# Performance work log

Measured on AMD Instinct MI355X. Metric: run time of the kernel, lower is better.

Reference implementation:

```python
import math
import jax
import jax.numpy as jnp
from jax import lax


D_MODEL = 1024
BATCH = 16
SEQ = 4096
DEPTH = 2

N_EVEN = (DEPTH + 1) // 2
N_ODD = DEPTH // 2
N_DIR = 2
EPS = 1e-6
CONV_W = 4

SSD_WIDTH = D_MODEL
SSD_HEADDIM = 64
SSD_HEADS = SSD_WIDTH // SSD_HEADDIM
SSD_GROUPS = 4
SSD_HPG = SSD_HEADS // SSD_GROUPS
SSD_STATE = 128
SSD_XBC = SSD_WIDTH + 2 * SSD_GROUPS * SSD_STATE
SSD_CHUNK = 64

LRU_WIDTH = D_MODEL
LRU_BLOCKS = 16
LRU_BLOCK = LRU_WIDTH // LRU_BLOCKS
LRU_C = 8.0

CONV_CH = SSD_XBC + LRU_WIDTH
EVEN_IN = CONV_CH + SSD_WIDTH + LRU_WIDTH + N_DIR * SSD_HEADS
EVEN_MIX = SSD_WIDTH + LRU_WIDTH

HGRN_WIDTH = D_MODEL
HGRN_HEADDIM = 128
HGRN_HEADS = HGRN_WIDTH // HGRN_HEADDIM
HGRN_CHUNK = 32
HGRN_SCALE = HGRN_HEADDIM ** -0.5
ODD_IN = 5 * HGRN_WIDTH

D_FF = 4 * D_MODEL


def rmsnorm(u, g):
    uf = u.astype(jnp.float32)
    uf = uf * lax.rsqrt(jnp.mean(uf * uf, axis=-1, keepdims=True) + EPS)
    return (uf * g.astype(jnp.float32)).astype(u.dtype)


def centred_conv(u, w, b):
    s_ = u.shape[1]
    pad_l = (CONV_W - 1) // 2
    up = jnp.pad(u, ((0, 0), (pad_l, CONV_W - 1 - pad_l), (0, 0)))
    out = b
    for k in range(CONV_W):
        out = out + up[:, k:k + s_] * w[k]
    return out


def dir_stack(u_f, u_b):
    return jnp.stack([u_f, jnp.flip(u_b, axis=1)], axis=0)


def two_dir(u):
    return dir_stack(u, u)


def merge_dir(y):
    return y[0] + jnp.flip(y[1], axis=1)


def linear_scan(a, b):
    def step(h, ab):
        h = ab[0] * h + ab[1]
        return h, h
    h0 = jnp.zeros_like(a[:, :, 0])
    _, h = lax.scan(step, h0, (jnp.moveaxis(a, 2, 0), jnp.moveaxis(b, 2, 0)))
    return jnp.moveaxis(h, 0, 2)


def ssd_chunked(x, dt, a, bm, cm):
    r_, b_, s_ = x.shape[:3]
    n_chunks = s_ // SSD_CHUNK

    def chunks(u):
        u = u.reshape(r_, b_, n_chunks, SSD_CHUNK, *u.shape[3:])
        return jnp.moveaxis(u, 2, 0)

    xdt = (x * dt[..., None]).reshape(r_, b_, s_, SSD_GROUPS, SSD_HPG, SSD_HEADDIM)
    da = (dt * a[:, None, None, :]).reshape(r_, b_, s_, SSD_GROUPS, SSD_HPG)
    mask = jnp.tril(jnp.ones((SSD_CHUNK, SSD_CHUNK), dtype=bool))[:, :, None, None]

    def step(state, inp):
        xc, dac, bc, cc = inp
        cum = jnp.cumsum(dac, axis=2)
        seg = cum[:, :, :, None] - cum[:, :, None, :]
        decay = jnp.exp(jnp.where(mask, seg, -jnp.inf))
        cb = jnp.einsum('rbtgn,rbsgn->rbtsg', cc, bc)
        y_in = jnp.einsum('rbtsg,rbtsge,rbsgep->rbtgep', cb, decay, xc)
        y_st = jnp.einsum('rbtgn,rbgepn->rbtgep', cc, state) * jnp.exp(cum)[..., None]
        last = cum[:, :, -1]
        w_s = jnp.exp(last[:, :, None] - cum)
        state = state * jnp.exp(last)[..., None, None] + jnp.einsum(
            'rbsgn,rbsge,rbsgep->rbgepn', bc, w_s, xc)
        return state, y_in + y_st

    state0 = jnp.zeros((r_, b_, SSD_GROUPS, SSD_HPG, SSD_HEADDIM, SSD_STATE), jnp.float32)
    _, y = lax.scan(step, state0, (chunks(xdt), chunks(da), chunks(bm), chunks(cm)))
    return jnp.moveaxis(y, 0, 2).reshape(r_, b_, s_, SSD_HEADS, SSD_HEADDIM)


def gla_chunked(q, k, v, log_f):
    r_, b_, s_ = q.shape[:3]
    n_chunks = s_ // HGRN_CHUNK

    def chunks(u):
        u = u.reshape(r_, b_, n_chunks, HGRN_CHUNK, *u.shape[3:])
        return jnp.moveaxis(u, 2, 0)

    mask = jnp.tril(jnp.ones((HGRN_CHUNK, HGRN_CHUNK), dtype=bool))

    def step(state, inp):
        qc, kc, vc, gc = inp
        bcum = jnp.cumsum(gc, axis=2)
        q_t = qc * jnp.exp(bcum)
        k_t = kc * jnp.exp(-bcum)
        att = jnp.where(mask, jnp.einsum('rbthk,rbshk->rbhts', q_t, k_t), 0.0)
        y = jnp.einsum('rbhts,rbshv->rbthv', att, vc) + jnp.einsum(
            'rbthk,rbhkv->rbthv', q_t, state)
        last = bcum[:, :, -1]
        state = state * jnp.exp(last)[..., None] + jnp.einsum(
            'rbshk,rbshv->rbhkv', kc * jnp.exp(last[:, :, None] - bcum), vc)
        return state, y

    state0 = jnp.zeros((r_, b_, HGRN_HEADS, HGRN_HEADDIM, HGRN_HEADDIM), jnp.float32)
    _, y = lax.scan(step, state0, (chunks(q), chunks(k), chunks(v), chunks(log_f)))
    return jnp.moveaxis(y, 0, 2).reshape(r_, b_, s_, HGRN_HEADS, HGRN_HEADDIM)


def mamba2_mixer(xbc, z, dt_raw, a_log, dt_bias, d_skip, norm_w):
    f32 = jnp.float32
    b_, s_, _ = xbc.shape
    xbc = xbc.astype(f32)
    xs = xbc[..., :SSD_WIDTH].reshape(b_, s_, SSD_HEADS, SSD_HEADDIM)
    bm = xbc[..., SSD_WIDTH:SSD_WIDTH + SSD_GROUPS * SSD_STATE].reshape(b_, s_, SSD_GROUPS, SSD_STATE)
    cm = xbc[..., SSD_WIDTH + SSD_GROUPS * SSD_STATE:].reshape(b_, s_, SSD_GROUPS, SSD_STATE)
    dt = jax.nn.softplus(dt_raw.astype(f32) + dt_bias.astype(f32))
    dtd = dir_stack(dt[:, :, 0], dt[:, :, 1])
    a = -jnp.exp(a_log.astype(f32))
    y = merge_dir(ssd_chunked(two_dir(xs), dtd, a, two_dir(bm), two_dir(cm)))
    y = (y + d_skip.astype(f32)[:, None] * xs).reshape(b_, s_, SSD_WIDTH)
    u = (y * jax.nn.silu(z.astype(f32))).reshape(b_, s_, SSD_GROUPS, SSD_WIDTH // SSD_GROUPS)
    u = u * lax.rsqrt(jnp.mean(u * u, axis=-1, keepdims=True) + EPS)
    return u.reshape(b_, s_, SSD_WIDTH) * norm_w.astype(f32)


def rglru_mixer(u, gate, w_a, b_a, w_x, b_x, lam):
    f32 = jnp.float32
    b_, s_, _ = u.shape
    ud = two_dir(u.astype(f32))
    ub = ud.reshape(N_DIR, b_, s_, LRU_BLOCKS, LRU_BLOCK)
    r_gate = jax.nn.sigmoid(jnp.einsum('rbsnc,rncd->rbsnd', ub, w_a.astype(f32)).reshape(
        N_DIR, b_, s_, LRU_WIDTH) + b_a.astype(f32)[:, None, None])
    i_gate = jax.nn.sigmoid(jnp.einsum('rbsnc,rncd->rbsnd', ub, w_x.astype(f32)).reshape(
        N_DIR, b_, s_, LRU_WIDTH) + b_x.astype(f32)[:, None, None])
    log_a = -LRU_C * r_gate * jax.nn.softplus(-lam.astype(f32))[:, None, None]
    inp = jnp.sqrt(-jnp.expm1(2.0 * log_a)) * (i_gate * ud)
    h = merge_dir(linear_scan(jnp.exp(log_a), inp))
    return h * jax.nn.gelu(gate.astype(f32))


def hgrn2_mixer(q, f_raw, inp, gate, lb, norm_w):
    f32 = jnp.float32
    b_, s_, _ = q.shape
    f_raw = f_raw.astype(f32)
    lb = lb.astype(f32)
    log_f = jnp.logaddexp(jnp.log(lb), jnp.log1p(-lb) + jax.nn.log_sigmoid(f_raw))
    k = (1.0 - lb) * jax.nn.sigmoid(-f_raw)

    def heads(u):
        return u.reshape(N_DIR, b_, s_, HGRN_HEADS, HGRN_HEADDIM)

    qd = heads(two_dir(q.astype(f32) * HGRN_SCALE))
    kd = heads(dir_stack(k[:, :, 0], k[:, :, 1]))
    gd = heads(dir_stack(log_f[:, :, 0], log_f[:, :, 1]))
    vd = heads(two_dir(inp.astype(f32)))
    o = merge_dir(gla_chunked(qd, kd, vd, gd))
    o = o * lax.rsqrt(jnp.mean(o * o, axis=-1, keepdims=True) + EPS)
    o = o * norm_w.astype(f32).reshape(HGRN_HEADS, HGRN_HEADDIM)
    return o.reshape(b_, s_, HGRN_WIDTH) * jax.nn.silu(gate.astype(f32))


def setup_inputs(seed: int = 0) -> dict:
    key = jax.random.key(seed)
    ks = jax.random.split(key, 24)
    f32 = jnp.float32

    def nrm(k, shape, scale):
        return jax.random.normal(k, shape, f32) * scale

    x = nrm(ks[0], (BATCH, SEQ, D_MODEL), 1.0)
    even_w_in = nrm(ks[1], (N_EVEN, D_MODEL, EVEN_IN), D_MODEL ** -0.5)
    even_conv_w = nrm(ks[2], (N_EVEN, CONV_W, CONV_CH), CONV_W ** -0.5)
    even_conv_b = nrm(ks[3], (N_EVEN, CONV_CH), 0.01)
    ssd_a_log = jnp.log(jax.random.uniform(ks[4], (N_EVEN, N_DIR, SSD_HEADS), f32, 1.0, 16.0))
    dt0 = jnp.exp(jax.random.uniform(ks[5], (N_EVEN, N_DIR, SSD_HEADS), f32,
                                     math.log(1e-3), math.log(1e-1)))
    ssd_dt_bias = dt0 + jnp.log(-jnp.expm1(-dt0))
    ssd_d = 1.0 + nrm(ks[6], (N_EVEN, SSD_HEADS), 0.1)
    ssd_norm_w = 1.0 + nrm(ks[7], (N_EVEN, SSD_WIDTH), 0.1)
    lru_w_a = nrm(ks[8], (N_EVEN, N_DIR, LRU_BLOCKS, LRU_BLOCK, LRU_BLOCK), LRU_BLOCK ** -0.5)
    lru_b_a = nrm(ks[9], (N_EVEN, N_DIR, LRU_WIDTH), 0.01)
    lru_w_x = nrm(ks[10], (N_EVEN, N_DIR, LRU_BLOCKS, LRU_BLOCK, LRU_BLOCK), LRU_BLOCK ** -0.5)
    lru_b_x = nrm(ks[11], (N_EVEN, N_DIR, LRU_WIDTH), 0.01)
    a0 = jax.random.uniform(ks[12], (N_EVEN, N_DIR, LRU_WIDTH), f32, 0.9, 0.999)
    p0 = a0 ** (1.0 / LRU_C)
    lru_lambda = jnp.log(p0) - jnp.log1p(-p0)
    even_w_out = nrm(ks[13], (N_EVEN, EVEN_MIX, D_MODEL), EVEN_MIX ** -0.5)
    odd_w_in = nrm(ks[14], (N_ODD, D_MODEL, ODD_IN), D_MODEL ** -0.5)
    hgrn_lb_logits = nrm(ks[15], (DEPTH, HGRN_WIDTH), 0.1)
    hgrn_norm_w = 1.0 + nrm(ks[16], (N_ODD, HGRN_WIDTH), 0.1)
    odd_w_out = nrm(ks[17], (N_ODD, HGRN_WIDTH, D_MODEL), HGRN_WIDTH ** -0.5)
    norm_mix = 1.0 + nrm(ks[18], (DEPTH, D_MODEL), 0.1)
    norm_mlp = 1.0 + nrm(ks[19], (DEPTH, D_MODEL), 0.1)
    mlp_w1 = nrm(ks[20], (DEPTH, D_MODEL, D_FF), D_MODEL ** -0.5)
    mlp_w2 = nrm(ks[21], (DEPTH, D_FF, D_MODEL), D_FF ** -0.5)
    norm_final = 1.0 + nrm(ks[22], (D_MODEL,), 0.1)
    return {'x': x, 'even_w_in': even_w_in, 'even_conv_w': even_conv_w,
            'even_conv_b': even_conv_b, 'ssd_a_log': ssd_a_log, 'ssd_dt_bias': ssd_dt_bias,
            'ssd_d': ssd_d, 'ssd_norm_w': ssd_norm_w, 'lru_w_a': lru_w_a, 'lru_b_a': lru_b_a,
            'lru_w_x': lru_w_x, 'lru_b_x': lru_b_x, 'lru_lambda': lru_lambda,
            'even_w_out': even_w_out, 'odd_w_in': odd_w_in, 'hgrn_lb_logits': hgrn_lb_logits,
            'hgrn_norm_w': hgrn_norm_w, 'odd_w_out': odd_w_out, 'norm_mix': norm_mix,
            'norm_mlp': norm_mlp, 'mlp_w1': mlp_w1, 'mlp_w2': mlp_w2, 'norm_final': norm_final}


def reference(x, even_w_in, even_conv_w, even_conv_b, ssd_a_log, ssd_dt_bias, ssd_d,
              ssd_norm_w, lru_w_a, lru_b_a, lru_w_x, lru_b_x, lru_lambda, even_w_out,
              odd_w_in, hgrn_lb_logits, hgrn_norm_w, odd_w_out, norm_mix, norm_mlp,
              mlp_w1, mlp_w2, norm_final):
    b_, s_, _ = x.shape
    p_lb = jax.nn.softmax(hgrn_lb_logits.astype(jnp.float32), axis=0)
    lb_all = jnp.cumsum(p_lb, axis=0) - p_lb[0]
    for l in range(DEPTH):
        h = rmsnorm(x, norm_mix[l])
        if l % 2 == 0:
            j = l // 2
            proj = h @ even_w_in[j]
# ... rest of the reference not shown
```

## Files before the change

kernel.hip:

```cpp
#include <hip/hip_runtime.h>
#include <hip/hip_cooperative_groups.h>
#include <cstdio>
namespace cg = cooperative_groups;

#ifndef GEMM_STAGGER
#define GEMM_STAGGER 0
#endif
#ifndef TR_GATHER
#define TR_GATHER 0
#endif
#define LAS __attribute__((address_space(3)))
typedef unsigned short u16;
typedef short bf16x8 __attribute__((ext_vector_type(8)));
typedef float f32x4 __attribute__((ext_vector_type(4)));
typedef float f32x2 __attribute__((ext_vector_type(2)));
typedef unsigned u32x4 __attribute__((ext_vector_type(4)));
typedef unsigned u32x2 __attribute__((ext_vector_type(2)));

constexpr int NTOK = 65536, DM = 1024, SEQ = 4096;
constexpr int PLD = 5120;
constexpr int LDS_BYTES = 131072 + 16;
constexpr float EPS = 1e-6f;

constexpr size_t WS_WIN0 = 0;
// ... 214 lines not shown
#undef PG8_BAR
#undef PG8_SCHED
}
}

__device__ __forceinline__ void transpose_job(const float* W, int K, int N, int Npad, u16* dst, const float* gain, u16* tile) {
    const int tid = threadIdx.x, kt = K / 64, ntiles = (Npad / 64) * kt;
    for (int t0 = blockIdx.x; t0 < ntiles; t0 += 2 * gridDim.x) {
        __syncthreads();
        f32x4 v[2][2]; float gk[2][2];
#pragma unroll
        for (int tt = 0; tt < 2; ++tt) { const int t = t0 + tt * gridDim.x; const bool ok = t < ntiles; const int k0 = ok ? (t % kt) * 64 : 0, n0 = ok ? (t / kt) * 64 : 0;
#pragma unroll
            for (int i = 0; i < 2; ++i) { const int k = (tid >> 4) + 32 * i, n = n0 + (tid & 15) * 4;
                v[tt][i] = (f32x4){0.f, 0.f, 0.f, 0.f}; if (ok && n < N) v[tt][i] = *(const f32x4*)(W + (size_t)(k0 + k) * N + n);
                gk[tt][i] = gain ? gain[k0 + k] : 1.0f; } }
#pragma unroll
        for (int tt = 0; tt < 2; ++tt)
#pragma unroll
            for (int i = 0; i < 2; ++i) { const int k = (tid >> 4) + 32 * i, n4 = (tid & 15) * 4;
#pragma unroll
                for (int j = 0; j < 4; ++j) tile[tt * 64 * 72 + (n4 + j) * 72 + k] = f2bf(v[tt][i][j] * gk[tt][i]); }
        __syncthreads();
#pragma unroll
        for (int tt = 0; tt < 2; ++tt) { const int t = t0 + tt * gridDim.x;
            if (t < ntiles) { const int k0 = (t % kt) * 64, n0 = (t / kt) * 64; const int n = tid >> 3, k8 = (tid & 7) * 8;
                const u32x4 w = *(const u32x4*)(tile + tt * 64 * 72 + n * 72 + k8); *(u32x4*)(dst + (size_t)(n0 + n) * K + k0 + k8) = w; } }
    }
}
__device__ __forceinline__ void prep_phase(const Args& A, unsigned char* smem) {
    u16* tile = (u16*)smem; unsigned char* ws = A.ws;
    transpose_job(A.in[1], 1024, 5152, 5376, (u16*)(ws + WS_WIN0), A.in[18], tile);
    transpose_job(A.in[13], 2048, 1024, 1024, (u16*)(ws + WS_WOUT0), nullptr, tile);
    transpose_job(A.in[20], 1024, 4096, 4096, (u16*)(ws + WS_WUP0), A.in[19], tile);
    transpose_job(A.in[20] + (size_t)1024 * 4096, 1024, 4096, 4096, (u16*)(ws + WS_WUP1), A.in[19] + 1024, tile);
    transpose_job(A.in[21], 4096, 1024, 1024, (u16*)(ws + WS_WDN0), nullptr, tile);
    transpose_job(A.in[21] + (size_t)4096 * 1024, 4096, 1024, 1024, (u16*)(ws + WS_WDN1), nullptr, tile);
    transpose_job(A.in[14], 1024, 5120, 5120, (u16*)(ws + WS_WIN1), A.in[18] + 1024, tile);
    transpose_job(A.in[17], 1024, 1024, 1024, (u16*)(ws + WS_WOUT1), nullptr, tile);
    const int tid = threadIdx.x, lane = tid & 63, wave = tid >> 6;
    float* ss = (float*)(ws + WS_SS); u16* xb = (u16*)(ws + WS_XB); const float* x = A.in[0];
    const int stride = gridDim.x * 8;
    for (int row0 = blockIdx.x * 8 + wave; row0 < NTOK; row0 += 2 * stride) {
        f32x4 v[2][4]; float s2[2] = {0.f, 0.f};
#pragma unroll
        for (int rr = 0; rr < 2; ++rr) { const int row = (row0 + rr * stride < NTOK) ? row0 + rr * stride : row0;
#pragma unroll
            for (int i = 0; i < 4; ++i) v[rr][i] = *(const f32x4*)(x + (size_t)row * DM + lane * 4 + 256 * i); }
#pragma unroll
        for (int rr = 0; rr < 2; ++rr) { const int row = (row0 + rr * stride < NTOK) ? row0 + rr * stride : row0;
#pragma unroll
            for (int i = 0; i < 4; ++i) { const size_t o = (size_t)row * DM + lane * 4 + 256 * i; const f32x4 q = v[rr][i];
                s2[rr] += q[0] * q[0] + q[1] * q[1] + q[2] * q[2] + q[3] * q[3]; u32x2 w; w.x = pk2(q[0], q[1]); w.y = pk2(q[2], q[3]); *(u32x2*)(xb + o) = w; } }
#pragma unroll
        for (int d = 1; d < 64; d <<= 1) { s2[0] += __shfl_xor(s2[0], d); s2[1] += __shfl_xor(s2[1], d); }
        if (lane == 0) { ss[row0] = s2[0]; if (row0 + stride < NTOK) ss[row0 + stride] = s2[1]; }
    }
}

typedef short v4i16_t __attribute__((ext_vector_type(4)));
__device__ __forceinline__ v4i16_t lds_tr(const u16* p) { return __builtin_amdgcn_ds_read_tr16_b64_v4i16((LAS v4i16_t*)p); }
__device__ __forceinline__ bf16x8 tr_frag(const u16* base, int pitch, int k0, int x0, int lane) {
#if TR_GATHER
    const u16* a = base + (k0 + 8 * (lane >> 4)) * pitch + x0 + (lane & 15);
    bf16x8 r;
#pragma unroll
    for (int e = 0; e < 8; ++e) r[e] = (short)a[e * pitch];
    return r;
#else
    const int g = lane >> 4, q = (lane & 15) >> 2, p = lane & 3;
    const u16* a = base + (k0 + 8 * g + q) * pitch + x0 + 4 * p;
    const v4i16_t lo = lds_tr(a), hi = lds_tr(a + 4 * pitch);
    return (bf16x8){lo[0], lo[1], lo[2], lo[3], hi[0], hi[1], hi[2], hi[3]};
#endif
}
__device__ __forceinline__ void ssd_phase(const Args& A, unsigned char* smem, const bool dry) {
    u16* Cb = (u16*)smem;
    u16* Bb = Cb + 64 * 136;
    u16* Sb = Bb + 64 * 136;
    u16* Xb0 = Sb + 64 * 136;
    u16* XWb = Xb0 + 2 * 64 * 72;
    u16* Mb = XWb + 64 * 72;
    float* yb = (float*)(Mb + 64 * 72);
    float* cw = yb + 64 * 68;
    float* cumv = cw; float* dtv = cumv + 64; float* wv = dtv + 64; float* ecv = wv + 64; float* etot = ecv + 64;
    const int tid = threadIdx.x, lane = tid & 63, wave = tid >> 6;
    u16* proj = (u16*)(A.ws + WS_PROJ); u16* tmp1 = (u16*)A.out; const float* dtraw = (const float*)(A.ws + WS_DT);
    const float* conv_w = A.in[2]; const float* conv_b = A.in[3];
    const int it = wave & 3, hh = wave >> 2, r16 = lane & 15, q4 = lane >> 4;
    for (int u = blockIdx.x; u < 256; u += gridDim.x) {
        const int b = u >> 4, h = u & 15, g = h >> 2;
        __syncthreads();
        const float Dh = A.in[6][h];
        for (int dir = 0; dir < 2; ++dir) {
            const float a_neg = -__expf(A.in[4][dir * 16 + h]); const float dtb = A.in[5][dir * 16 + h];
            f32x4 Sacc[4];
#pragma unroll
            for (int j = 0; j < 4; ++j) Sacc[j] = (f32x4){0.f, 0.f, 0.f, 0.f};
            __syncthreads();
            for (int e = tid; e < 64 * 136 / 2; e += 512) ((unsigned*)Sb)[e] = 0u;
            u32x4 pre[5]; float dpre = 0.f;
#define SSD_ISSUE(BT) do { \
    _Pragma("unroll") for (int k = 0; k < 5; ++k) { const int it_ = tid + 512 * k; const int o_ = it_ % 40, i_ = it_ / 40; \
        const int t_ = dir ? (SEQ - 1 - ((BT) * 64 + i_)) : ((BT) * 64 + i_); \
        const int col_ = o_ < 8 ? 64 * h + 8 * o_ : (o_ < 24 ? 1024 + 128 * g + 8 * (o_ - 8) : 1536 + 128 * g + 8 * (o_ - 24)); \
        pre[k] = *(const u32x4*)(proj + (size_t)(b * SEQ + t_) * PLD + col_); } \
    if (tid < 64) { const int t_ = dir ? (SEQ - 1 - ((BT) * 64 + tid)) : ((BT) * 64 + tid); dpre = dtraw[(size_t)(b * SEQ + t_) * 32 + dir * 16 + h]; } } while (0)
            SSD_ISSUE(0);
            for (int bt = 0; bt < 64; ++bt) {
                u16* Xb = Xb0 + (bt & 1) * (64 * 72);
#pragma unroll
                for (int k = 0; k < 5; ++k) { const int it_ = tid + 512 * k; const int o = it_ % 40, i = it_ / 40;
                    if (o < 8) *(u32x4*)(Xb + i * 72 + 8 * o) = pre[k];
                    else if (o < 24) *(u32x4*)(Bb + i * 136 + 8 * (o - 8)) = pre[k];
                    else *(u32x4*)(Cb + i * 136 + 8 * (o - 24)) = pre[k]; }
                if (tid < 64) {
                    const float v = dpre + dtb; const float dt = v > 20.f ? v : log1pf(__expf(v));
                    float c = dt * a_neg;
#pragma unroll
                    for (int d = 1; d < 64; d <<= 1) { const float tv = __shfl_up(c, d); if (lane >= d) c += tv; }
                    const float tot = __shfl(c, 63);
                    cumv[lane] = c; dtv[lane] = dt; wv[lane] = dt * __expf(tot - c); ecv[lane] = __expf(c); if (lane == 0) etot[0] = __expf(tot); }
                if (bt + 1 < 64) { SSD_ISSUE(bt + 1); }
                __syncthreads();
                { const int j = tid >> 3, p8 = (tid & 7) * 8; float f[8]; unpack8(*(const u32x4*)(Xb + j * 72 + p8), f); const float w = wv[j];
#pragma unroll
                    for (int e = 0; e < 8; ++e) f[e] *= w;
                    *(u32x4*)(XWb + j * 72 + p8) = pack8(f); }
                f32x4 yst[2];
                {
                    bf16x8 cf[4], bfr[2][4], sf[2][4];
#pragma unroll
                    for (int ks = 0; ks < 4; ++ks) cf[ks] = *(const bf16x8*)(Cb + (16 * it + r16) * 136 + 32 * ks + 8 * q4);
#pragma unroll
                    for (int jj = 0; jj < 2; ++jj)
#pragma unroll
                        for (int ks = 0; ks < 4; ++ks) bfr[jj][ks] = *(const bf16x8*)(Bb + (16 * (2 * hh + jj) + r16) * 136 + 32 * ks + 8 * q4);
#pragma unroll
                    for (int pp = 0; pp < 2; ++pp)
#pragma unroll
                        for (int ks = 0; ks < 4; ++ks) sf[pp][ks] = *(const bf16x8*)(Sb + (16 * (2 * hh + pp) + r16) * 136 + 32 * ks + 8 * q4);
                    const int i = 16 * it + r16; const float ci = cumv[i];
                    f32x4 cj[2], dj[2];
#pragma unroll
                    for (int jj = 0; jj < 2; ++jj) { cj[jj] = *(const f32x4*)(cumv + 16 * (2 * hh + jj) + 4 * q4); dj[jj] = *(const f32x4*)(dtv + 16 * (2 * hh + jj) + 4 * q4); }
                    __builtin_amdgcn_sched_barrier(0);
                    f32x4 gacc[2];
#pragma unroll
                    for (int jj = 0; jj < 2; ++jj) { gacc[jj] = (f32x4){0.f, 0.f, 0.f, 0.f};
#pragma unroll
                        for (int ks = 0; ks < 4; ++ks) gacc[jj] = __builtin_amdgcn_mfma_f32_16x16x32_bf16(bfr[jj][ks], cf[ks], gacc[jj], 0, 0, 0); }
#pragma unroll
                    for (int pp = 0; pp < 2; ++pp) { yst[pp] = (f32x4){0.f, 0.f, 0.f, 0.f};
#pragma unroll
                        for (int ks = 0; ks < 4; ++ks) yst[pp] = __builtin_amdgcn_mfma_f32_16x16x32_bf16(sf[pp][ks], cf[ks], yst[pp], 0, 0, 0); }
#pragma unroll
                    for (int jj = 0; jj < 2; ++jj) { const int jt = 2 * hh + jj; float m[4];
#pragma unroll
                        for (int r = 0; r < 4; ++r) { const int j = 16 * jt + 4 * q4 + r; m[r] = (j <= i) ? gacc[jj][r] * __expf(ci - cj[jj][r]) * dj[jj][r] : 0.f; }
                        u32x2 outw; outw.x = pk2(m[0], m[1]); outw.y = pk2(m[2], m[3]);
                        *(u32x2*)(Mb + (16 * it + r16) * 72 + 16 * jt + 4 * q4) = outw; }
                }
                __syncthreads();
                {
                    bf16x8 mf[2], xf[2][2], af[2], xwf[4][2];
#pragma unroll
                    for (int ks = 0; ks < 2; ++ks) mf[ks] = *(const bf16x8*)(Mb + (16 * it + r16) * 72 + 32 * ks + 8 * q4);
#pragma unroll
                    for (int pp = 0; pp < 2; ++pp)
#pragma unroll
                        for (int ks = 0; ks < 2; ++ks) xf[pp][ks] = tr_frag(Xb, 72, 32 * ks, 16 * (2 * hh + pp), lane);
#pragma unroll
                    for (int ks = 0; ks < 2; ++ks) af[ks] = tr_frag(Bb, 136, 32 * ks, 16 * wave, lane);
#pragma unroll
                    for (int pt = 0; pt < 4; ++pt)
#pragma unroll
                        for (int ks = 0; ks < 2; ++ks) xwf[pt][ks] = tr_frag(XWb, 72, 32 * ks, 16 * pt, lane);
                    const float ec1 = ecv[16 * it + r16]; const float et = etot[0];
                    __builtin_amdgcn_sched_barrier(0);
#pragma unroll
                    for (int pt = 0; pt < 4; ++pt) Sacc[pt] = Sacc[pt] * et;
                    f32x4 yin[2];
#pragma unroll
                    for (int pp = 0; pp < 2; ++pp) { yin[pp] = (f32x4){0.f, 0.f, 0.f, 0.f};
#pragma unroll
                        for (int ks = 0; ks < 2; ++ks) yin[pp] = __builtin_amdgcn_mfma_f32_16x16x32_bf16(xf[pp][ks], mf[ks], yin[pp], 0, 0, 0); }
#pragma unroll
                    for (int pt = 0; pt < 4; ++pt)
#pragma unroll
                        for (int ks = 0; ks < 2; ++ks) Sacc[pt] = __builtin_amdgcn_mfma_f32_16x16x32_bf16(af[ks], xwf[pt][ks], Sacc[pt], 0, 0, 0);
#pragma unroll
                    for (int pp = 0; pp < 2; ++pp) { const int pt = 2 * hh + pp;
                        *(f32x4*)(yb + (16 * it + r16) * 68 + 16 * pt + 4 * q4) = yin[pp] + yst[pp] * ec1; }
#pragma unroll
                    for (int pt = 0; pt < 4; ++pt) { u32x2 w; w.x = pk2(Sacc[pt][0], Sacc[pt][1]); w.y = pk2(Sacc[pt][2], Sacc[pt][3]);
                        *(u32x2*)(Sb + (16 * pt + r16) * 136 + 16 * wave + 4 * q4) = w; }
                }
                __syncthreads();
                { const int i = tid >> 3, p8 = (tid & 7) * 8; const int t = dir ? (SEQ - 1 - (bt * 64 + i)) : (bt * 64 + i); const size_t tok = (size_t)(b * SEQ + t);
                    float y[8];
#pragma unroll
                    for (int j = 0; j < 8; ++j) y[j] = yb[i * 68 + p8 + j];
                    if (dir == 0) {
                        { float xf[8]; unpack8(*(const u32x4*)(Xb + i * 72 + p8), xf);
#pragma unroll
                        for (int j = 0; j < 8; ++j) y[j] += Dh * xf[j]; }
                        if (!dry) *(u32x4*)(tmp1 + tok * 1024 + 64 * h + p8) = pack8(y);
                    } else {
                        float yf[8], z[8]; unpack8(*(const u32x4*)(tmp1 + tok * 1024 + 64 * h + p8), yf);
                        u16* zp = proj + tok * PLD + 3072 + 64 * h + p8; unpack8(*(const u32x4*)zp, z);
#pragma unroll
                        for (int j = 0; j < 8; ++j) y[j] = (y[j] + yf[j]) * siluf_(z[j]);
                        if (!dry) *(u32x4*)zp = pack8(y);
                    } }
            }
        }
    }
}

__device__ __forceinline__ void lru_phase(const Args& A, unsigned char* smem, const bool dry) {
    u16* wT = (u16*)smem;
    u16* ub = wT + 2 * 64 * 72;
    float* aL = (float*)(ub + 128 * 72);
    float* bL = aL + 128 * 64;
    float* segP = bL + 128 * 64; float* segH = segP + 512;
    float* hcar = segH + 512;
    const int tid = threadIdx.x, lane = tid & 63, wave = tid >> 6;
    u16* proj = (u16*)(A.ws + WS_PROJ); u16* tmp2 = (u16*)(A.ws + WS_TMP2);
    const int si = tid >> 3, c8 = (tid & 7) * 8, r16 = lane & 15, q4 = lane >> 4;
    for (int u = blockIdx.x; u < 256; u += gridDim.x) {
        const int b = u >> 4, nb = u & 15;
        for (int dir = 0; dir < 2; ++dir) {
            __syncthreads();
            for (int e = tid; e < 8192; e += 512) { const int gate = e >> 12, c = (e >> 6) & 63, d = e & 63;
                const float v = (gate ? A.in[10] : A.in[8])[(size_t)((dir * 16 + nb) * 64 + c) * 64 + d]; wT[(gate * 64 + d) * 72 + c] = f2bf(v); }
            if (tid < 64) hcar[tid] = 0.f;
            float ba[4], bx[4], sp[4];
#pragma unroll
            for (int dt = 0; dt < 4; ++dt) { const int ch = dir * 1024 + 64 * nb + 16 * dt + r16; ba[dt] = A.in[9][ch]; bx[dt] = A.in[11][ch];
                const float ml = -A.in[12][ch]; sp[dt] = ml > 20.f ? ml : log1pf(__expf(ml)); }
            u32x4 lpre[2];
#define LRU_ISSUE(BT) do { _Pragma("unroll") for (int k = 0; k < 2; ++k) { const int i_ = si + 64 * k; const int t_ = dir ? (SEQ - 1 - ((BT) * 128 + i_)) : ((BT) * 128 + i_); \
        lpre[k] = *(const u32x4*)(proj + (size_t)(b * SEQ + t_) * PLD + 2048 + 64 * nb + c8); } } while (0)
            LRU_ISSUE(0);
            for (int bt = 0; bt < 32; ++bt) {
                *(u32x4*)(ub + si * 72 + c8) = lpre[0]; *(u32x4*)(ub + (si + 64) * 72 + c8) = lpre[1];
                if (bt + 1 < 32) { LRU_ISSUE(bt + 1); }
                u16 hfr[16], ggr[16];
#pragma unroll
                for (int ii = 0; ii < 16; ++ii) { hfr[ii] = 0; ggr[ii] = 0; }
                if (dir) {
#pragma unroll
                    for (int ii = 0; ii < 16; ++ii) { const int i = 16 * wave + ii; const size_t tok = (size_t)(b * SEQ + (SEQ - 1 - (bt * 128 + i)));
                        hfr[ii] = tmp2[tok * 1024 + 64 * nb + lane]; ggr[ii] = proj[tok * PLD + 4096 + 64 * nb + lane]; } }
                __syncthreads();
                { bf16x8 Af[2];
#pragma unroll
                    for (int ks = 0; ks < 2; ++ks) Af[ks] = *(const bf16x8*)(ub + (16 * wave + r16) * 72 + ks * 32 + q4 * 8);
#pragma unroll
                    for (int dt = 0; dt < 4; ++dt) { const int d = 16 * dt + r16;
                        f32x4 ga = (f32x4){0.f, 0.f, 0.f, 0.f}, gx = (f32x4){0.f, 0.f, 0.f, 0.f};
#pragma unroll
                        for (int ks = 0; ks < 2; ++ks) { const bf16x8 Ba = *(const bf16x8*)(wT + (d) * 72 + ks * 32 + q4 * 8); const bf16x8 Bx = *(const bf16x8*)(wT + (64 + d) * 72 + ks * 32 + q4 * 8);
                            ga = __builtin_amdgcn_mfma_f32_16x16x32_bf16(Af[ks], Ba, ga, 0, 0, 0); gx = __builtin_amdgcn_mfma_f32_16x16x32_bf16(Af[ks], Bx, gx, 0, 0, 0); }
#pragma unroll
                        for (int j = 0; j < 4; ++j) { const int i = 16 * wave + 4 * q4 + j;
                            const float ea = 1.0f + __expf(-(ga[j] + ba[dt])), ex = 1.0f + __expf(-(gx[j] + bx[dt])); const float rab = __builtin_amdgcn_rcpf(ea * ex);
                            const float rg = rab * ex, ig = rab * ea;
                            const float la = -8.0f * rg * sp[dt]; const float av = __expf(la); const float v2 = 2.0f * la;
                            const float em = (v2 > -0.02f) ? v2 * (1.0f + v2 * (0.5f + v2 * (1.0f / 6.0f))) : (av * av - 1.0f);
                            aL[i * 64 + d] = av; bL[i * 64 + d] = sqrtf(-em) * ig * bf2f(ub[i * 72 + d]); } } }
                __syncthreads();
                float Pr[16], Hr[16];
                { float P = 1.f, hl = 0.f;
#pragma unroll
                    for (int ii = 0; ii < 16; ++ii) { const int i = 16 * wave + ii; const float av = aL[i * 64 + lane], xv = bL[i * 64 + lane]; hl = av * hl + xv; P *= av; Pr[ii] = P; Hr[ii] = hl; }
                    segP[wave * 64 + lane] = P; segH[wave * 64 + lane] = hl; }
                __syncthreads();
                { float carry = hcar[(bt & 1) * 64 + lane];
                    for (int w2 = 0; w2 < wave; ++w2) carry = segP[w2 * 64 + lane] * carry + segH[w2 * 64 + lane];
#pragma unroll
                    for (int ii = 0; ii < 16; ++ii) { const int i = 16 * wave + ii; const float hv = Hr[ii] + Pr[ii] * carry;
                        const int t = dir ? (SEQ - 1 - (bt * 128 + i)) : (bt * 128 + i); const size_t tok = (size_t)(b * SEQ + t);
                        if (dir == 0) { if (!dry) tmp2[tok * 1024 + 64 * nb + lane] = f2bf(hv); }
                        else { const u16 r = f2bf((bf2f(hfr[ii]) + hv) * gelu_tanh(bf2f(ggr[ii]))); if (!dry) proj[tok * PLD + 4096 + 64 * nb + lane] = r; } }
                    if (wave == 7) hcar[((bt + 1) & 1) * 64 + lane] = segP[7 * 64 + lane] * carry + segH[7 * 64 + lane]; }
            }
#undef LRU_ISSUE
        }
    }
}

__device__ __forceinline__ void ssd_norm_phase(const Args& A) {
    const int tid = threadIdx.x, lane = tid & 63, wave = tid >> 6; u16* proj = (u16*)(A.ws + WS_PROJ);
    float nw[16];
#pragma unroll
    for (int j = 0; j < 16; ++j) nw[j] = A.in[7][16 * lane + j];
    const int stride = gridDim.x * 8;
    for (int row0 = blockIdx.x * 8 + wave; row0 < NTOK; row0 += 2 * stride) {
        u32x4 raw[2][2];
#pragma unroll
        for (int rr = 0; rr < 2; ++rr) { const u16* p = proj + (size_t)(row0 + rr * stride) * PLD + 3072 + 16 * lane; raw[rr][0] = *(const u32x4*)p; raw[rr][1] = *(const u32x4*)(p + 8); }
#pragma unroll
        for (int rr = 0; rr < 2; ++rr) { u16* p = proj + (size_t)(row0 + rr * stride) * PLD + 3072 + 16 * lane; float f[16]; unpack8(raw[rr][0], f); unpack8(raw[rr][1], f + 8);
            float s2 = 0.f;
#pragma unroll
            for (int j = 0; j < 16; ++j) s2 += f[j] * f[j];
            s2 += __shfl_xor(s2, 1); s2 += __shfl_xor(s2, 2); s2 += __shfl_xor(s2, 4); s2 += __shfl_xor(s2, 8);
            const float rs = rsqrtf(s2 * (1.0f / 256.0f) + EPS);
#pragma unroll
            for (int j = 0; j < 16; ++j) f[j] = f[j] * rs * nw[j];
            *(u32x4*)p = pack8(f); *(u32x4*)(p + 8) = pack8(f + 8); }
    }
}

__device__ __forceinline__ void hgrn_phase(const Args& A, unsigned char* smem, const bool dry) {
    u16* Qt = (u16*)smem;
    u16* Kt = Qt + 64 * 136;
    float* yb = (float*)smem;
    u16* Kw = Kt + 64 * 136;
    u16* Vb = Kw + 64 * 136;
    u16* Sb = Vb + 64 * 136;
    u16* Ab = Sb + 128 * 136;
    float* seg = (float*)(Ab + 64 * 72);
    float* decv = seg + 16 * 128;
    const int tid = threadIdx.x, lane = tid & 63, wave = tid >> 6;
    const int it = wave & 3, hh = wave >> 2, r16 = lane & 15, q4 = lane >> 4;
    const int cq = tid & 31, tg = tid >> 5, si = tid >> 3, c16 = (tid & 7) * 16;
    u16* proj = (u16*)(A.ws + WS_PROJ);
    for (int u = blockIdx.x; u < 256; u += gridDim.x) {
        const int b = u >> 4, dir = (u >> 3) & 1, h = u & 7;
        float lbk[4];
#pragma unroll
        for (int c = 0; c < 4; ++c) lbk[c] = sigmoidf_(A.in[15][1024 + 128 * h + 4 * cq + c] - A.in[15][128 * h + 4 * cq + c]);
        f32x4 Sacc[8];
#pragma unroll
        for (int j = 0; j < 8; ++j) Sacc[j] = (f32x4){0.f, 0.f, 0.f, 0.f};
        __syncthreads();
        for (int e = tid; e < 128 * 136 / 2; e += 512) ((unsigned*)Sb)[e] = 0u;
        u32x2 frp[4], qrp[4]; u32x4 vp0, vp1;
#define HG_ISSUE(BT) do { \
    _Pragma("unroll") for (int e = 0; e < 4; ++e) { const int i_ = 4 * tg + e; const int t_ = dir ? (SEQ - 1 - ((BT) * 64 + i_)) : ((BT) * 64 + i_); const u16* row_ = proj + (size_t)(b * SEQ + t_) * PLD + 128 * h + 4 * cq; \
        frp[e] = *(const u32x2*)(row_ + 1024 + dir * 1024); qrp[e] = *(const u32x2*)(row_); } \
    { const int t_ = dir ? (SEQ - 1 - ((BT) * 64 + si)) : ((BT) * 64 + si); const u16* row_ = proj + (size_t)(b * SEQ + t_) * PLD + 3072 + 128 * h + c16; vp0 = *(const u32x4*)row_; vp1 = *(const u32x4*)(row_ + 8); } } while (0)
        HG_ISSUE(0);
        for (int bt = 0; bt < 64; ++bt) {
            float Pl[4][4], kk[4][4];
            { float P[4] = {1.0f, 1.0f, 1.0f, 1.0f};
#pragma unroll
                for (int e = 0; e < 4; ++e) { const float fr[4] = {bf_lo(frp[e].x), bf_hi(frp[e].x), bf_lo(frp[e].y), bf_hi(frp[e].y)};
#pragma unroll
                    for (int c = 0; c < 4; ++c) { const float f = lbk[c] + (1.0f - lbk[c]) * sigmoidf_(fr[c]); P[c] *= f; Pl[e][c] = P[c]; kk[e][c] = 1.0f - f; } }
                *(f32x4*)(seg + tg * 128 + 4 * cq) = (f32x4){P[0], P[1], P[2], P[3]}; }
            { *(u32x4*)(Vb + si * 136 + c16) = vp0; *(u32x4*)(Vb + si * 136 + c16 + 8) = vp1; }
            __syncthreads();
            { f32x4 pre = (f32x4){1.f, 1.f, 1.f, 1.f}, tot = pre;
#pragma unroll
                for (int g2 = 0; g2 < 16; ++g2) { const f32x4 sv = *(const f32x4*)(seg + g2 * 128 + 4 * cq); tot = tot * sv; const f32x4 pv = pre * sv; pre = (g2 < tg) ? pv : pre; }
#pragma unroll
                for (int e = 0; e < 4; ++e) { const int i = 4 * tg + e; const float qv[4] = {bf_lo(qrp[e].x), bf_hi(qrp[e].x), bf_lo(qrp[e].y), bf_hi(qrp[e].y)};
                    float oq[4], ok[4], ow[4];
#pragma unroll
                    for (int c = 0; c < 4; ++c) { const float Pc = Pl[e][c] * pre[c]; const float rP = __builtin_amdgcn_rcpf(Pc);
                        oq[c] = qv[c] * 0.08838834764831845f * Pc; ok[c] = kk[e][c] * rP; ow[c] = kk[e][c] * tot[c] * rP; }
                    u32x2 w; w.x = pk2(oq[0], oq[1]); w.y = pk2(oq[2], oq[3]); *(u32x2*)(Qt + i * 136 + 4 * cq) = w;
                    w.x = pk2(ok[0], ok[1]); w.y = pk2(ok[2], ok[3]); *(u32x2*)(Kt + i * 136 + 4 * cq) = w;
                    w.x = pk2(ow[0], ow[1]); w.y = pk2(ow[2], ow[3]); *(u32x2*)(Kw + i * 136 + 4 * cq) = w; }
                if (tg == 0) *(f32x4*)(decv + 4 * cq) = tot; }
            if (bt + 1 < 64) { HG_ISSUE(bt + 1); }
            __syncthreads();
            f32x4 yst[4];
            {
                bf16x8 aq[4], kf[2][4];
#pragma unroll
                for (int ks = 0; ks < 4; ++ks) aq[ks] = *(const bf16x8*)(Qt + (16 * it + r16) * 136 + 32 * ks + 8 * q4);
#pragma unroll
                for (int jj = 0; jj < 2; ++jj)
#pragma unroll
                    for (int ks = 0; ks < 4; ++ks) kf[jj][ks] = *(const bf16x8*)(Kt + (16 * (2 * hh + jj) + r16) * 136 + 32 * ks + 8 * q4);
                __builtin_amdgcn_sched_barrier(0);
                f32x4 gacc[2];
#pragma unroll
                for (int jj = 0; jj < 2; ++jj) { gacc[jj] = (f32x4){0.f, 0.f, 0.f, 0.f};
#pragma unroll
                    for (int ks = 0; ks < 4; ++ks) gacc[jj] = __builtin_amdgcn_mfma_f32_16x16x32_bf16(kf[jj][ks], aq[ks], gacc[jj], 0, 0, 0); }
#pragma unroll
                for (int half = 0; half < 2; ++half) {
                    bf16x8 sf[2][4];
#pragma unroll
                    for (int v2 = 0; v2 < 2; ++v2)
#pragma unroll
                        for (int ks = 0; ks < 4; ++ks) sf[v2][ks] = *(const bf16x8*)(Sb + (16 * (4 * hh + 2 * half + v2) + r16) * 136 + 32 * ks + 8 * q4);
                    __builtin_amdgcn_sched_barrier(0);
#pragma unroll
                    for (int v2 = 0; v2 < 2; ++v2) { f32x4 acc = (f32x4){0.f, 0.f, 0.f, 0.f};
#pragma unroll
                        for (int ks = 0; ks < 4; ++ks) acc = __builtin_amdgcn_mfma_f32_16x16x32_bf16(sf[v2][ks], aq[ks], acc, 0, 0, 0);
                        yst[2 * half + v2] = acc; } }
                const int i = 16 * it + r16;
#pragma unroll
                for (int jj = 0; jj < 2; ++jj) { const int jt = 2 * hh + jj; float m[4];
#pragma unroll
                    for (int r = 0; r < 4; ++r) { const int j = 16 * jt + 4 * q4 + r; m[r] = (j <= i) ? gacc[jj][r] : 0.f; }
                    u32x2 outw; outw.x = pk2(m[0], m[1]); outw.y = pk2(m[2], m[3]);
                    *(u32x2*)(Ab + (16 * it + r16) * 72 + 16 * jt + 4 * q4) = outw; }
            }
            __syncthreads();
            {
                bf16x8 aa[2], af[2], vf[8][2];
#pragma unroll
                for (int ks = 0; ks < 2; ++ks) { aa[ks] = *(const bf16x8*)(Ab + (16 * it + r16) * 72 + 32 * ks + 8 * q4); af[ks] = tr_frag(Kw, 136, 32 * ks, 16 * wave, lane); }
#pragma unroll
                for (int vt = 0; vt < 8; ++vt)
#pragma unroll
                    for (int ks = 0; ks < 2; ++ks) vf[vt][ks] = tr_frag(Vb, 136, 32 * ks, 16 * vt, lane);
                const f32x4 dec = *(const f32x4*)(decv + 16 * wave + 4 * q4);
                __builtin_amdgcn_sched_barrier(0);
#pragma unroll
                for (int vv = 0; vv < 4; ++vv) { const int vt = 4 * hh + vv; f32x4 acc = yst[vv];
#pragma unroll
                    for (int ks = 0; ks < 2; ++ks) acc = __builtin_amdgcn_mfma_f32_16x16x32_bf16((hh ? vf[4 + vv][ks] : vf[vv][ks]), aa[ks], acc, 0, 0, 0);
                    *(f32x4*)(yb + (16 * it + r16) * 132 + 16 * vt + 4 * q4) = acc; }
#pragma unroll
                for (int vt = 0; vt < 8; ++vt) { Sacc[vt] = Sacc[vt] * dec;
#pragma unroll
                    for (int ks = 0; ks < 2; ++ks) Sacc[vt] = __builtin_amdgcn_mfma_f32_16x16x32_bf16(af[ks], vf[vt][ks], Sacc[vt], 0, 0, 0);
                    u32x2 w; w.x = pk2(Sacc[vt][0], Sacc[vt][1]); w.y = pk2(Sacc[vt][2], Sacc[vt][3]);
                    *(u32x2*)(Sb + (16 * vt + r16) * 136 + 16 * wave + 4 * q4) = w; }
            }
            __syncthreads();
            { const int t = dir ? (SEQ - 1 - (bt * 64 + si)) : (bt * 64 + si); u16* dst = proj + (size_t)(b * SEQ + t) * PLD + 1024 + dir * 1024 + 128 * h + c16;
                float f[16];
#pragma unroll
                for (int j = 0; j < 16; ++j) f[j] = yb[si * 132 + c16 + j];
                if (!dry) { *(u32x4*)dst = pack8(f); *(u32x4*)(dst + 8) = pack8(f + 8); } }
        }
    }
}
__device__ __forceinline__ void hgrn_norm_phase(const Args& A) {
    const int tid = threadIdx.x, lane = tid & 63, wave = tid >> 6; u16* proj = (u16*)(A.ws + WS_PROJ);
    float nw[16];
#pragma unroll
    for (int j = 0; j < 16; ++j) nw[j] = A.in[16][16 * lane + j];
    const int stride = gridDim.x * 8;
    for (int row0 = blockIdx.x * 8 + wave; row0 < NTOK; row0 += 2 * stride) {
        u32x4 raw[2][6];
#pragma unroll
        for (int rr = 0; rr < 2; ++rr) { const u16* p = proj + (size_t)(row0 + rr * stride) * PLD + 16 * lane;
            raw[rr][0] = *(const u32x4*)(p + 1024); raw[rr][1] = *(const u32x4*)(p + 1032); raw[rr][2] = *(const u32x4*)(p + 2048); raw[rr][3] = *(const u32x4*)(p + 2056);
            raw[rr][4] = *(const u32x4*)(p + 4096); raw[rr][5] = *(const u32x4*)(p + 4104); }
#pragma unroll
        for (int rr = 0; rr < 2; ++rr) { u16* p = proj + (size_t)(row0 + rr * stride) * PLD + 16 * lane; float f[16], g[16];
            unpack8(raw[rr][0], f); unpack8(raw[rr][1], f + 8); unpack8(raw[rr][2], g); unpack8(raw[rr][3], g + 8);
            float s2 = 0.f;
#pragma unroll
            for (int j = 0; j < 16; ++j) { f[j] += g[j]; s2 += f[j] * f[j]; }
            s2 += __shfl_xor(s2, 1); s2 += __shfl_xor(s2, 2); s2 += __shfl_xor(s2, 4);
            const float rs = rsqrtf(s2 * (1.0f / 128.0f) + EPS);
            unpack8(raw[rr][4], g); unpack8(raw[rr][5], g + 8);
#pragma unroll
            for (int j = 0; j < 16; ++j) f[j] = f[j] * rs * nw[j] * siluf_(g[j]);
            *(u32x4*)p = pack8(f); *(u32x4*)(p + 8) = pack8(f + 8); }
    }
}
__device__ __forceinline__ void final_norm_phase(const Args& A) {
    const u16* xb = (const u16*)(A.ws + WS_XB); const float* ss4 = (const float*)(A.ws + WS_SSP) + (size_t)3 * NTOK * 16; float* out = A.out; const float* nf = A.in[22];
    const int c8 = (threadIdx.x & 127) * 8;
    const f32x4 g0 = *(const f32x4*)(nf + c8), g1 = *(const f32x4*)(nf + c8 + 4);
    for (int row = blockIdx.x * 4 + (threadIdx.x >> 7); row < NTOK; row += gridDim.x * 8) {
        const u32x4 r0 = *(const u32x4*)(xb + (size_t)row * DM + c8); const int row2 = (row + (int)gridDim.x * 4 < NTOK) ? row + (int)gridDim.x * 4 : row; const u32x4 r1 = *(const u32x4*)(xb + (size_t)row2 * DM + c8);
        float s0, s1;
        { const f32x4 p0 = *(const f32x4*)(ss4 + (size_t)row * 16), p1 = *(const f32x4*)(ss4 + (size_t)row * 16 + 4), p2 = *(const f32x4*)(ss4 + (size_t)row * 16 + 8), p3 = *(const f32x4*)(ss4 + (size_t)row * 16 + 12);
            s0 = ((((p0[0] + p0[1]) + (p0[2] + p0[3])) + ((p1[0] + p1[1]) + (p1[2] + p1[3]))) + (((p2[0] + p2[1]) + (p2[2] + p2[3])) + ((p3[0] + p3[1]) + (p3[2] + p3[3])))); }
        { const f32x4 p0 = *(const f32x4*)(ss4 + (size_t)row2 * 16), p1 = *(const f32x4*)(ss4 + (size_t)row2 * 16 + 4), p2 = *(const f32x4*)(ss4 + (size_t)row2 * 16 + 8), p3 = *(const f32x4*)(ss4 + (size_t)row2 * 16 + 12);
            s1 = ((((p0[0] + p0[1]) + (p0[2] + p0[3])) + ((p1[0] + p1[1]) + (p1[2] + p1[3]))) + (((p2[0] + p2[1]) + (p2[2] + p2[3])) + ((p3[0] + p3[1]) + (p3[2] + p3[3])))); }
        float f[8]; unpack8(r0, f); float rs = rsqrtf(s0 * (1.0f / 1024.0f) + EPS);
        *(f32x4*)(out + (size_t)row * DM + c8) = (f32x4){f[0], f[1], f[2], f[3]} * rs * g0; *(f32x4*)(out + (size_t)row * DM + c8 + 4) = (f32x4){f[4], f[5], f[6], f[7]} * rs * g1;
        unpack8(r1, f); rs = rsqrtf(s1 * (1.0f / 1024.0f) + EPS);
        *(f32x4*)(out + (size_t)row2 * DM + c8) = (f32x4){f[0], f[1], f[2], f[3]} * rs * g0; *(f32x4*)(out + (size_t)row2 * DM + c8 + 4) = (f32x4){f[4], f[5], f[6], f[7]} * rs * g1;
    }
}

#define XB_TMO      128
#define XB_XCNT(j)  (256  + 64 * (j))
#define XB_XSUB(j)  (1280 + 64 * (j))
#define XB_XGEN(j)  (2304 + 64 * (j))
#define XB_TOP      3328
#define XB_TOPGEN   3392
#define XCD_BAR_WORDS 3456
#define XB_SPIN_CAP (1u << 18)
__device__ __forceinline__ unsigned xb_ld(unsigned* p)              { return __hip_atomic_load(p, __ATOMIC_RELAXED, __HIP_MEMORY_SCOPE_AGENT); }
__device__ __forceinline__ unsigned xb_add(unsigned* p, unsigned v) { return __hip_atomic_fetch_add(p, v, __ATOMIC_RELAXED, __HIP_MEMORY_SCOPE_AGENT); }
__device__ __forceinline__ unsigned xb_xcc_id() { return (unsigned)__builtin_amdgcn_s_getreg((3 << 11) | 20) & 0xFu; }
#define XB_SPIN(cond, bar) do { unsigned _sp = 0; while (cond) { __builtin_amdgcn_s_sleep(1); \
    if ((++_sp & 255u) == 0u) { if (xb_ld(&(bar)[XB_TMO])) break; if (_sp > XB_SPIN_CAP) { atomicAdd(&(bar)[XB_TMO], 1u); break; } } } } while (0)
struct XcdBarrier { unsigned* bar; unsigned x; volatile LAS unsigned* st; };
__device__ __forceinline__ XcdBarrier xcd_barrier_post(unsigned* bar, volatile LAS unsigned* st) {
    XcdBarrier b; b.bar = bar; b.x = xb_xcc_id(); b.st = st;
    if (threadIdx.x == 0) (void)xb_add(&bar[XB_XCNT(b.x)], 1u);
    return b;
}
__device__ __forceinline__ void xcd_barrier_complete(unsigned* bar, unsigned x, unsigned& nloc, unsigned& nx) {
    const unsigned G = gridDim.x * gridDim.y * gridDim.z;
    unsigned sum, cnt, mine, sp = 0u;
    for (;;) {
        sum = 0u; cnt = 0u; mine = 0u;
#pragma unroll
        for (unsigned j = 0; j < 16; ++j) { const unsigned c = xb_ld(&bar[XB_XCNT(j)]); sum += c; cnt += (c > 0u) ? 1u : 0u; mine = (j == x) ? c : mine; }
        if (sum == G) break;
        __builtin_amdgcn_s_sleep(1);
        if ((++sp & 255u) == 0u) { if (xb_ld(&bar[XB_TMO])) break; if (sp > XB_SPIN_CAP) { atomicAdd(&bar[XB_TMO], 1u); break; } }
    }
    nloc = mine > 0u ? mine : 1u; nx = cnt > 0u ? cnt : 1u;
}
__device__ __forceinline__ void xcd_barrier(const XcdBarrier& b) {
    asm volatile("s_waitcnt vmcnt(0)" ::: "memory");
    __syncthreads();
// ... 185 lines not shown
```

Before: 5.802 ms.

## Transpose MFMA output staging and vectorize LRU gather/scatter through LDS

Swaps the MFMA operand order in the SSD and HGRN output paths so each lane holds a column strip. Results are then written to an unpadded LDS tile with scalar stores: stride 64 for SSD and 128 for HGRN, replacing padded strides of 68 and 132. The LRU backward-direction loads and all LRU output stores are converted from per-element 16-bit global accesses to 128-bit vector accesses, staged through an LDS transpose buffer. This aims to cut uncoalesced narrow global traffic, at the cost of extra LDS traffic and possible bank conflicts from dropping the padding.

```diff
diff --git a/kernel.hip b/kernel.hip
--- a/kernel.hip
+++ b/kernel.hip
@@ -320,7 +320,7 @@
     u16* XWb = Xb0 + 2 * 64 * 72;
     u16* Mb = XWb + 64 * 72;
     float* yb = (float*)(Mb + 64 * 72);
-    float* cw = yb + 64 * 68;
+    float* cw = yb + 4096;
     float* cumv = cw; float* dtv = cumv + 64; float* wv = dtv + 64; float* ecv = wv + 64; float* etot = ecv + 64;
     const int tid = threadIdx.x, lane = tid & 63, wave = tid >> 6;
     u16* proj = (u16*)(A.ws + WS_PROJ); u16* tmp1 = (u16*)A.out; const float* dtraw = (const float*)(A.ws + WS_DT);
@@ -391,7 +391,7 @@
 #pragma unroll
                     for (int pp = 0; pp < 2; ++pp) { yst[pp] = (f32x4){0.f, 0.f, 0.f, 0.f};
 #pragma unroll
-                        for (int ks = 0; ks < 4; ++ks) yst[pp] = __builtin_amdgcn_mfma_f32_16x16x32_bf16(sf[pp][ks], cf[ks], yst[pp], 0, 0, 0); }
+                        for (int ks = 0; ks < 4; ++ks) yst[pp] = __builtin_amdgcn_mfma_f32_16x16x32_bf16(cf[ks], sf[pp][ks], yst[pp], 0, 0, 0); }
 #pragma unroll
                     for (int jj = 0; jj < 2; ++jj) { const int jt = 2 * hh + jj; float m[4];
 #pragma unroll
@@ -414,7 +414,7 @@
                     for (int pt = 0; pt < 4; ++pt)
 #pragma unroll
                         for (int ks = 0; ks < 2; ++ks) xwf[pt][ks] = tr_frag(XWb, 72, 32 * ks, 16 * pt, lane);
-                    const float ec1 = ecv[16 * it + r16]; const float et = etot[0];
+                    const f32x4 ec = *(const f32x4*)(ecv + 16 * it + 4 * q4); const float et = etot[0];
                     __builtin_amdgcn_sched_barrier(0);
 #pragma unroll
                     for (int pt = 0; pt < 4; ++pt) Sacc[pt] = Sacc[pt] * et;
@@ -422,14 +422,15 @@
 #pragma unroll
                     for (int pp = 0; pp < 2; ++pp) { yin[pp] = (f32x4){0.f, 0.f, 0.f, 0.f};
 #pragma unroll
-                        for (int ks = 0; ks < 2; ++ks) yin[pp] = __builtin_amdgcn_mfma_f32_16x16x32_bf16(xf[pp][ks], mf[ks], yin[pp], 0, 0, 0); }
+                        for (int ks = 0; ks < 2; ++ks) yin[pp] = __builtin_amdgcn_mfma_f32_16x16x32_bf16(mf[ks], xf[pp][ks], yin[pp], 0, 0, 0); }
 #pragma unroll
                     for (int pt = 0; pt < 4; ++pt)
 #pragma unroll
                         for (int ks = 0; ks < 2; ++ks) Sacc[pt] = __builtin_amdgcn_mfma_f32_16x16x32_bf16(af[ks], xwf[pt][ks], Sacc[pt], 0, 0, 0);
 #pragma unroll
                     for (int pp = 0; pp < 2; ++pp) { const int pt = 2 * hh + pp;
-                        *(f32x4*)(yb + (16 * it + r16) * 68 + 16 * pt + 4 * q4) = yin[pp] + yst[pp] * ec1; }
+#pragma unroll
+                        for (int r = 0; r < 4; ++r) { const int i = 16 * it + 4 * q4 + r; yb[i * 64 + 16 * pt + r16] = yin[pp][r] + ec[r] * yst[pp][r]; } }
 #pragma unroll
                     for (int pt = 0; pt < 4; ++pt) { u32x2 w; w.x = pk2(Sacc[pt][0], Sacc[pt][1]); w.y = pk2(Sacc[pt][2], Sacc[pt][3]);
                         *(u32x2*)(Sb + (16 * pt + r16) * 136 + 16 * wave + 4 * q4) = w; }
@@ -438,7 +439,7 @@
                 { const int i = tid >> 3, p8 = (tid & 7) * 8; const int t = dir ? (SEQ - 1 - (bt * 64 + i)) : (bt * 64 + i); const size_t tok = (size_t)(b * SEQ + t);
                     float y[8];
 #pragma unroll
-                    for (int j = 0; j < 8; ++j) y[j] = yb[i * 68 + p8 + j];
+                    for (int j = 0; j < 8; ++j) y[j] = yb[i * 64 + p8 + j];
                     if (dir == 0) {
                         { float xf[8]; unpack8(*(const u32x4*)(Xb + i * 72 + p8), xf);
 #pragma unroll
@@ -484,13 +485,13 @@
             for (int bt = 0; bt < 32; ++bt) {
                 *(u32x4*)(ub + si * 72 + c8) = lpre[0]; *(u32x4*)(ub + (si + 64) * 72 + c8) = lpre[1];
                 if (bt + 1 < 32) { LRU_ISSUE(bt + 1); }
-                u16 hfr[16], ggr[16];
-#pragma unroll
-                for (int ii = 0; ii < 16; ++ii) { hfr[ii] = 0; ggr[ii] = 0; }
+                u32x4 hfp[2], ggp[2];
+#pragma unroll
+                for (int q = 0; q < 2; ++q) { hfp[q] = (u32x4){0u, 0u, 0u, 0u}; ggp[q] = hfp[q]; }
                 if (dir) {
 #pragma unroll
-                    for (int ii = 0; ii < 16; ++ii) { const int i = 16 * wave + ii; const size_t tok = (size_t)(b * SEQ + (SEQ - 1 - (bt * 128 + i)));
-                        hfr[ii] = tmp2[tok * 1024 + 64 * nb + lane]; ggr[ii] = proj[tok * PLD + 4096 + 64 * nb + lane]; } }
+                    for (int q = 0; q < 2; ++q) { const int pp = lane + 64 * q; const int i = 16 * wave + (pp >> 3); const size_t tok = (size_t)(b * SEQ + (SEQ - 1 - (bt * 128 + i)));
+                        hfp[q] = *(const u32x4*)(tmp2 + tok * 1024 + 64 * nb + 8 * (pp & 7)); ggp[q] = *(const u32x4*)(proj + tok * PLD + 4096 + 64 * nb + 8 * (pp & 7)); } }
                 __syncthreads();
                 { bf16x8 Af[2];
 #pragma unroll
@@ -517,11 +518,22 @@
                 __syncthreads();
                 { float carry = hcar[(bt & 1) * 64 + lane];
                     for (int w2 = 0; w2 < wave; ++w2) carry = segP[w2 * 64 + lane] * carry + segH[w2 * 64 + lane];
-#pragma unroll
-                    for (int ii = 0; ii < 16; ++ii) { const int i = 16 * wave + ii; const float hv = Hr[ii] + Pr[ii] * carry;
+                    u16* hfT = (u16*)(aL + 16 * wave * 64); u16* gT = hfT + 16 * 64;
+                    if (dir) {
+#pragma unroll
+                        for (int q = 0; q < 2; ++q) { const int pp = lane + 64 * q; *(u32x4*)(hfT + (pp >> 3) * 64 + 8 * (pp & 7)) = hfp[q]; *(u32x4*)(gT + (pp >> 3) * 64 + 8 * (pp & 7)) = ggp[q]; } }
+                    asm volatile("" ::: "memory");
+#pragma unroll
+                    for (int ii = 0; ii < 16; ++ii) { const float hv = Hr[ii] + Pr[ii] * carry;
+                        float ov = hv;
+                        if (dir) ov = (bf2f(hfT[ii * 64 + lane]) + hv) * gelu_tanh(bf2f(gT[ii * 64 + lane]));
+                        hfT[ii * 64 + lane] = f2bf(ov); }
+                    asm volatile("" ::: "memory");
+#pragma unroll
+                    for (int q = 0; q < 2; ++q) { const int pp = lane + 64 * q; const int i = 16 * wave + (pp >> 3);
                         const int t = dir ? (SEQ - 1 - (bt * 128 + i)) : (bt * 128 + i); const size_t tok = (size_t)(b * SEQ + t);
-                        if (dir == 0) { if (!dry) tmp2[tok * 1024 + 64 * nb + lane] = f2bf(hv); }
-                        else { const u16 r = f2bf((bf2f(hfr[ii]) + hv) * gelu_tanh(bf2f(ggr[ii]))); if (!dry) proj[tok * PLD + 4096 + 64 * nb + lane] = r; } }
+                        const u32x4 w = *(const u32x4*)(hfT + (pp >> 3) * 64 + 8 * (pp & 7));
+                        if (!dry) { if (dir == 0) *(u32x4*)(tmp2 + tok * 1024 + 64 * nb + 8 * (pp & 7)) = w; else *(u32x4*)(proj + tok * PLD + 4096 + 64 * nb + 8 * (pp & 7)) = w; } }
                     if (wave == 7) hcar[((bt + 1) & 1) * 64 + lane] = segP[7 * 64 + lane] * carry + segH[7 * 64 + lane]; }
             }
 #undef LRU_ISSUE
@@ -633,7 +645,7 @@
 #pragma unroll
                     for (int v2 = 0; v2 < 2; ++v2) { f32x4 acc = (f32x4){0.f, 0.f, 0.f, 0.f};
 #pragma unroll
-                        for (int ks = 0; ks < 4; ++ks) acc = __builtin_amdgcn_mfma_f32_16x16x32_bf16(sf[v2][ks], aq[ks], acc, 0, 0, 0);
+                        for (int ks = 0; ks < 4; ++ks) acc = __builtin_amdgcn_mfma_f32_16x16x32_bf16(aq[ks], sf[v2][ks], acc, 0, 0, 0);
                         yst[2 * half + v2] = acc; } }
                 const int i = 16 * it + r16;
 #pragma unroll
@@ -657,8 +669,9 @@
 #pragma unroll
                 for (int vv = 0; vv < 4; ++vv) { const int vt = 4 * hh + vv; f32x4 acc = yst[vv];
 #pragma unroll
-                    for (int ks = 0; ks < 2; ++ks) acc = __builtin_amdgcn_mfma_f32_16x16x32_bf16((hh ? vf[4 + vv][ks] : vf[vv][ks]), aa[ks], acc, 0, 0, 0);
-                    *(f32x4*)(yb + (16 * it + r16) * 132 + 16 * vt + 4 * q4) = acc; }
+                    for (int ks = 0; ks < 2; ++ks) acc = __builtin_amdgcn_mfma_f32_16x16x32_bf16(aa[ks], (hh ? vf[4 + vv][ks] : vf[vv][ks]), acc, 0, 0, 0);
+#pragma unroll
+                    for (int r = 0; r < 4; ++r) yb[(16 * it + 4 * q4 + r) * 128 + 16 * vt + r16] = acc[r]; }
 #pragma unroll
                 for (int vt = 0; vt < 8; ++vt) { Sacc[vt] = Sacc[vt] * dec;
 #pragma unroll
@@ -670,7 +683,7 @@
             { const int t = dir ? (SEQ - 1 - (bt * 64 + si)) : (bt * 64 + si); u16* dst = proj + (size_t)(b * SEQ + t) * PLD + 1024 + dir * 1024 + 128 * h + c16;
                 float f[16];
 #pragma unroll
-                for (int j = 0; j < 16; ++j) f[j] = yb[si * 132 + c16 + j];
+                for (int j = 0; j < 16; ++j) f[j] = yb[si * 128 + c16 + j];
                 if (!dry) { *(u32x4*)dst = pack8(f); *(u32x4*)(dst + 8) = pack8(f + 8); } }
         }
     }
```

Result: no change. 5.762 ms, median of 2 (-0.7%).
